# Performance work log

Hardware: AMD Instinct MI355X
Metric: run time of the kernel (lower is better)

## Reference

```python
"""Bidirectional hybrid encoder trunk: DEPTH parallel-branch residual layers plus a final RMSNorm.

Each layer: h = RMSNorm(x); ONE combined input projection of h whose columns are split among
  branch A: HGRN2 gated linear recurrence with state expansion (8 heads, 128x128 state per head),
            one forward and one backward chunkwise scan with separate forget gates and lower bounds,
            summed, per-head RMSNorm, times a SiLU gate path;
  branch B: chunked spatial gating unit (gMLP), u * (W_s v + b) with a full (bidirectional) 128x128
            position-mixing matrix per channel group over chunks of 128 positions, times a SiLU gate path;
  two per-channel sigmoid merge gates computed from h.
Branches are projected to D_MODEL, merged as sigmoid(g_A)*P_A(y_A) + sigmoid(g_B)*P_B(y_B), passed
through ONE output projection and added to the residual stream.

Input  x: (BATCH, SEQ, D_MODEL) float32.  Output: (BATCH, SEQ, D_MODEL).
"""
import jax, jax.numpy as jnp
from jax import lax

D_MODEL = 1024
BATCH = 8
SEQ = 4096
DEPTH = 4

HGRN_KDIM = 128
HGRN_VDIM = 128
HGRN_HEADS = D_MODEL // HGRN_KDIM
HGRN_WIDTH = HGRN_HEADS * HGRN_KDIM
GLA_CHUNK = 64
SG_CHUNK = 128
SG_GROUP_CH = 128
SG_GROUPS = D_MODEL // SG_GROUP_CH
SG_WIDTH = SG_GROUPS * SG_GROUP_CH
IN_SPLITS = (HGRN_WIDTH, HGRN_WIDTH, HGRN_WIDTH, HGRN_WIDTH, HGRN_WIDTH,
             SG_WIDTH, SG_WIDTH, SG_WIDTH, D_MODEL, D_MODEL)
IN_WIDTH = 5 * HGRN_WIDTH + 3 * SG_WIDTH + 2 * D_MODEL
RMS_EPS = 1e-6
LN_EPS = 1e-5
LB_FLOOR = 1e-20


def _rmsnorm(x, w, eps=RMS_EPS):
    xf = x.astype(jnp.float32)
    y = xf * lax.rsqrt(jnp.mean(xf * xf, axis=-1, keepdims=True) + eps)
    return (y * w.astype(jnp.float32)).astype(x.dtype)


def _layernorm(x, w, b, eps=LN_EPS):
    xf = x.astype(jnp.float32)
    mu = jnp.mean(xf, axis=-1, keepdims=True)
    var = jnp.mean(jnp.square(xf - mu), axis=-1, keepdims=True)
    y = (xf - mu) * lax.rsqrt(var + eps)
    return (y * w.astype(jnp.float32) + b.astype(jnp.float32)).astype(x.dtype)


def _gla_chunked(q, k, v, log_f):
    """S_t = diag(f_t) S_{t-1} + k_t v_t^T ; o_t = S_t^T q_t, chunkwise.
    q, k, log_f: (B, H, S, dk); v: (B, H, S, dv); returns (B, H, S, dv)."""
    b, h, s, dk = q.shape
    dv = v.shape[-1]
    n = s // GLA_CHUNK

    def to_chunks(t):
        return jnp.moveaxis(t.reshape(b, h, n, GLA_CHUNK, t.shape[-1]), 2, 0)

    qc, kc, vc = to_chunks(q), to_chunks(k), to_chunks(v)
    gc = jnp.cumsum(to_chunks(log_f), axis=-2)
    mask = jnp.tril(jnp.ones((GLA_CHUNK, GLA_CHUNK), dtype=bool))[:, :, None]

    def step(state, xs):
        qb, kb, vb, gb = xs
        diff = gb[..., :, None, :] - gb[..., None, :, :]
        decay = jnp.where(mask, jnp.exp(jnp.where(mask, diff, 0.0)), 0.0)
        attn = jnp.einsum('bhtd,bhsd,bhtsd->bhts', qb, kb, decay)
        o = jnp.einsum('bhts,bhsv->bhtv', attn, vb)
        o = o + jnp.einsum('bhtd,bhdv->bhtv', qb * jnp.exp(gb), state)
        g_last = gb[..., -1:, :]
        k_dec = kb * jnp.exp(g_last - gb)
        state = state * jnp.exp(g_last[..., 0, :])[..., None] + jnp.einsum('bhsd,bhsv->bhdv', k_dec, vb)
        return state, o

    state0 = jnp.zeros((b, h, dk, dv), jnp.float32)
    _, outs = lax.scan(step, state0, (qc, kc, vc, gc))
    return jnp.moveaxis(outs, 0, 2).reshape(b, h, s, dv)


def _hgrn2_forget(f_raw, lb):
    """f = lb + (1 - lb) * sigmoid(z); returns (k = 1 - f, log f) in float32."""
    z = f_raw.astype(jnp.float32)
    k = (1.0 - lb) * jax.nn.sigmoid(-z)
    log_f = jnp.logaddexp(jnp.log(jnp.maximum(lb, LB_FLOOR)),
                          jnp.log1p(-lb) + jax.nn.log_sigmoid(z))
    return k, log_f


def _hgrn2_branch(q_raw, ffwd_raw, fbwd_raw, i_raw, g_raw, lb_fwd, lb_bwd, gnorm_w):
    """Bidirectional HGRN2 with output group norm and SiLU gate. Inputs (B,S,HGRN_WIDTH)."""
    b, s, _ = q_raw.shape

    def heads(t):
        return t.reshape(b, s, HGRN_HEADS, -1).transpose(0, 2, 1, 3).astype(jnp.float32)

    def flip(t):
        return jnp.flip(t, axis=2)

    q = heads(jax.nn.silu(q_raw)) * (HGRN_KDIM ** -0.5)
    v = heads(i_raw)
    k_f, g_f = _hgrn2_forget(ffwd_raw, lb_fwd)
    k_b, g_b = _hgrn2_forget(fbwd_raw, lb_bwd)
    o_fwd = _gla_chunked(q, heads(k_f), v, heads(g_f))
    o_bwd = flip(_gla_chunked(flip(q), flip(heads(k_b)), flip(v), flip(heads(g_b))))
    o = (o_fwd + o_bwd).transpose(0, 2, 1, 3)
    o = _rmsnorm(o, gnorm_w).reshape(b, s, HGRN_HEADS * HGRN_VDIM)
    return (o * jax.nn.silu(g_raw.astype(jnp.float32))).astype(q_raw.dtype)


def _spatial_gating_branch(u_raw, v_raw, g_raw, ln_w, ln_b, w_s, b_s):
    """gMLP spatial gating over chunks of SG_CHUNK positions, per channel group, with SiLU gate."""
    b, s, _ = u_raw.shape
    u = jax.nn.gelu(u_raw)
    v = _layernorm(jax.nn.gelu(v_raw), ln_w, ln_b)
    vc = v.reshape(b, s // SG_CHUNK, SG_CHUNK, SG_GROUPS, SG_GROUP_CH)
    mixed = jnp.einsum('gts,bnsgc->bntgc', w_s, vc) + b_s.T[None, None, :, :, None]
    return u * mixed.reshape(b, s, SG_WIDTH) * jax.nn.silu(g_raw)


def setup_inputs(seed: int = 0) -> dict:
    key = jax.random.key(seed)
    ks = jax.random.split(key, 16)
    f32 = jnp.float32
    x = jax.random.normal(ks[0], (BATCH, SEQ, D_MODEL), f32)
    norm_w = 1.0 + 0.05 * jax.random.normal(ks[1], (DEPTH, D_MODEL), f32)
    w_in = jax.random.normal(ks[2], (DEPTH, D_MODEL, IN_WIDTH), f32) * D_MODEL ** -0.5
    lower_bounds = 0.1 * jax.random.normal(ks[3], (DEPTH, 2, HGRN_WIDTH), f32)
    gnorm_w = 1.0 + 0.05 * jax.random.normal(ks[4], (DEPTH, HGRN_VDIM), f32)
    ln_w = 1.0 + 0.05 * jax.random.normal(ks[5], (DEPTH, SG_WIDTH), f32)
    ln_b = 0.02 * jax.random.normal(ks[6], (DEPTH, SG_WIDTH), f32)
    w_s = jax.random.normal(ks[7], (DEPTH, SG_GROUPS, SG_CHUNK, SG_CHUNK), f32) * SG_CHUNK ** -0.5
    b_s = 1.0 + 0.1 * jax.random.normal(ks[8], (DEPTH, SG_GROUPS, SG_CHUNK), f32)
    w_proj_a = jax.random.normal(ks[9], (DEPTH, HGRN_WIDTH, D_MODEL), f32) * HGRN_WIDTH ** -0.5
    w_proj_b = jax.random.normal(ks[10], (DEPTH, SG_WIDTH, D_MODEL), f32) * SG_WIDTH ** -0.5
    w_out = jax.random.normal(ks[11], (DEPTH, D_MODEL, D_MODEL), f32) * D_MODEL ** -0.5
    final_norm_w = 1.0 + 0.05 * jax.random.normal(ks[12], (D_MODEL,), f32)
    return {"x": x, "norm_w": norm_w, "w_in": w_in, "lower_bounds": lower_bounds,
            "gnorm_w": gnorm_w, "ln_w": ln_w, "ln_b": ln_b, "w_s": w_s, "b_s": b_s,
            "w_proj_a": w_proj_a, "w_proj_b": w_proj_b, "w_out": w_out,
            "final_norm_w": final_norm_w}


def reference(x, norm_w, w_in, lower_bounds, gnorm_w, ln_w, ln_b, w_s, b_s,
              w_proj_a, w_proj_b, w_out, final_norm_w):
    lb = jax.nn.softmax(lower_bounds.astype(jnp.float32), axis=0)
    lb = jnp.cumsum(lb, axis=0) - lb[0]
    split_points = []
    acc = 0
    for size in IN_SPLITS[:-1]:
        acc += size
        split_points.append(acc)
    for layer in range(DEPTH):
        h = _rmsnorm(x, norm_w[layer])
        proj = jnp.einsum('bsd,de->bse', h, w_in[layer])
        (q_raw, ffwd_raw, fbwd_raw, i_raw, ga_raw,
         u_raw, v_raw, gb_raw, ma_raw, mb_raw) = jnp.split(proj, split_points, axis=-1)
        y_a = _hgrn2_branch(q_raw, ffwd_raw, fbwd_raw, i_raw, ga_raw,
                            lb[layer, 0], lb[layer, 1], gnorm_w[layer])
        y_b = _spatial_gating_branch(u_raw, v_raw, gb_raw, ln_w[layer], ln_b[layer],
                                     w_s[layer], b_s[layer])
        merged = (jax.nn.sigmoid(ma_raw) * jnp.einsum('bsw,wd->bsd', y_a, w_proj_a[layer])
                  + jax.nn.sigmoid(mb_raw) * jnp.einsum('bsw,wd->bsd', y_b, w_proj_b[layer]))
        x = x + jnp.einsum('bsd,de->bse', merged, w_out[layer])
    return _rmsnorm(x, final_norm_w)
```

## Files before the change

### kernel.hip

```cpp
#include <hip/hip_runtime.h>
#include <hip/hip_cooperative_groups.h>
#include <cstdio>
namespace cg = cooperative_groups;

#define LAS __attribute__((address_space(3)))
#define DI __device__ __forceinline__
typedef unsigned short bf16_t;
typedef short bf16x8 __attribute__((ext_vector_type(8)));
typedef float f32x4 __attribute__((ext_vector_type(4)));
typedef float f32x2 __attribute__((ext_vector_type(2)));
typedef float f32x16 __attribute__((ext_vector_type(16)));
typedef unsigned u32x4 __attribute__((ext_vector_type(4)));
typedef unsigned u32x2 __attribute__((ext_vector_type(2)));
typedef __bf16 bf16v2 __attribute__((ext_vector_type(2)));

constexpr int D = 1024, SEQ = 4096, MH = 16384, M_ALL = 32768, DEPTH = 4, NIN = 10240;
constexpr int LDS_BYTES = 147456;
constexpr float LOG2E = 1.4426950408889634f;
constexpr size_t ARR = (size_t)MH * D;

constexpr size_t WS_WIN = 1ull << 20;
constexpr size_t WS_WA = WS_WIN + (size_t)NIN * D * 2;
constexpr size_t WS_WB = WS_WA + (size_t)D * D * 2;
constexpr size_t WS_WO = WS_WB + (size_t)D * D * 2;
constexpr size_t WS_H = WS_WO + (size_t)D * D * 2;
constexpr size_t WS_OUT9 = WS_H + (size_t)M_ALL * D * 2;
constexpr size_t WS_OF = WS_OUT9 + 9 * ARR * 2;
constexpr size_t WS_X = WS_OF + 2 * ARR * 2;
constexpr size_t WS_AC = WS_X + (size_t)64 * 64 * 16384 * 2;
constexpr size_t WS_ST = WS_AC + (size_t)64 * 64 * 128 * 4;
constexpr size_t WS_LBT = WS_ST + (size_t)MH * 8;
constexpr size_t WS_END = WS_LBT + 4096 * 4;

DI unsigned pk2(float lo, float hi) { f32x2 v = {lo, hi}; bf16v2 r = __builtin_convertvector(v, bf16v2); return __builtin_bit_cast(unsigned, r); }
DI float bflo(unsigned w) { return __uint_as_float(w << 16); }
DI float bfhi(unsigned w) { return __uint_as_float(w & 0xffff0000u); }
DI float fexp2(float x) { return __builtin_amdgcn_exp2f(x); }
DI float frcp(float x) { return __builtin_amdgcn_rcpf(x); }
DI float sigmoidf_(float x) { return frcp(1.0f + fexp2(-x * LOG2E)); }
DI float siluf_(float x) { return x * sigmoidf_(x); }
DI float geluf_(float x) { const float t = x + 0.044715f * x * x * x; return x * frcp(1.0f + fexp2(-2.3022082f * t)); }
DI float wave_sum(float v) {
#pragma unroll
    for (int o = 1; o < 64; o <<= 1) v += __shfl_xor(v, o);
    return v;
}
#define LDS_WAIT() asm volatile("s_waitcnt lgkmcnt(0)" ::: "memory")
template <int CTRL, int ROWMASK, bool BC> DI float dpp_f(float x) { return __int_as_float(__builtin_amdgcn_update_dpp(0, __float_as_int(x), CTRL, ROWMASK, 0xf, BC)); }
DI int opaque_tid() { int t = threadIdx.x; asm volatile("" : "+v"(t)); return t; }


#define XB_TMO      128
#define XB_XCNT(j)  (256  + 64 * (j))
// ... 292 lines not shown
        const float rstd = rsqrtf(wave_sum(s) * (1.0f / D) + 1e-6f);
        u32x2* o8 = (u32x2*)(h + (size_t)m * D) + lane;
#pragma unroll
        for (int j = 0; j < 4; ++j) { u32x2 o; o.x = pk2(v[j].x * rstd * wv[j].x, v[j].y * rstd * wv[j].y); o.y = pk2(v[j].z * rstd * wv[j].z, v[j].w * rstd * wv[j].w); o8[64 * j] = o; }
    }
}
DI void phase_final(float* x, const float* w, int nrows, int G) {
    const int tid_ = opaque_tid(); const int lane = tid_ & 63, wave = __builtin_amdgcn_readfirstlane(tid_ >> 6);
    const int gw = blockIdx.x * 8 + wave, NGW = G * 8;
    f32x4 wv[4];
#pragma unroll
    for (int j = 0; j < 4; ++j) wv[j] = ((const f32x4*)w)[lane + 64 * j];
    for (int m = gw; m < nrows; m += NGW) {
        f32x4* xr = (f32x4*)(x + (size_t)m * D) + lane; f32x4 v[4]; float s = 0.f;
#pragma unroll
        for (int j = 0; j < 4; ++j) { v[j] = xr[64 * j]; s += (v[j].x * v[j].x + v[j].y * v[j].y) + (v[j].z * v[j].z + v[j].w * v[j].w); }
        const float rstd = rsqrtf(wave_sum(s) * (1.0f / D) + 1e-6f);
#pragma unroll
        for (int j = 0; j < 4; ++j) xr[64 * j] = v[j] * rstd * wv[j];
    }
}
#define MFMA32(a, b, c) __builtin_amdgcn_mfma_f32_32x32x16_bf16((a), (b), (c), 0, 0, 0)
struct S1Regs { u32x4 q0, q1, z0, z1, v0, v1; };
DI void s1_load(S1Regs& R, const bf16_t* Q, const bf16_t* Z, const bf16_t* Iv, int it, int tid) {
    const int c = it & 63, dir = (it >> 6) & 1, h = (it >> 7) & 7, b = it >> 10, j = tid >> 3, cg = tid & 7;
    const size_t off = ((size_t)b * SEQ + c * 64 + (dir ? 63 - j : j)) * D + h * 128 + 16 * cg;
    const bf16_t* zp = Z + (size_t)dir * ARR;
    R.q0 = *(const u32x4*)(Q + off); R.q1 = *(const u32x4*)(Q + off + 8);
    R.z0 = *(const u32x4*)(zp + off); R.z1 = *(const u32x4*)(zp + off + 8);
    R.v0 = *(const u32x4*)(Iv + off); R.v1 = *(const u32x4*)(Iv + off + 8);
}
DI void phase_s1(LAS unsigned char* lds, const bf16_t* Q, bf16_t* Z, const bf16_t* Iv, bf16_t* O, bf16_t* X, float* AC, const float* LBT, int G) {
    const int tid = opaque_tid(), lane = tid & 63, wave = __builtin_amdgcn_readfirstlane(tid >> 6);
    const int r = lane & 31, hh = lane >> 5, j8 = tid >> 3, cg8 = tid & 7;
    LAS bf16_t* TQ = (LAS bf16_t*)(lds);
    LAS bf16_t* TV = (LAS bf16_t*)(lds + 17408);
    LAS bf16_t* TZ = (LAS bf16_t*)(lds + 34816);
    LAS bf16_t* QS = (LAS bf16_t*)(lds + 52224);
    LAS bf16_t* KS = (LAS bf16_t*)(lds + 69632);
    LAS bf16_t* KHT = (LAS bf16_t*)(lds + 87040);
    LAS bf16_t* VT = (LAS bf16_t*)(lds + 105472);
    LAS bf16_t* PS = (LAS bf16_t*)(lds + 123904);
    LAS bf16_t* DS = TQ;
    S1Regs R;
    int it = blockIdx.x;
    if (it < 4096) s1_load(R, Q, Z, Iv, it, tid);
    __syncthreads();
    for (; it < 4096; it += G) {
        const int c = it & 63, dir = (it >> 6) & 1, h = (it >> 7) & 7, b = it >> 10, seq = (b * 8 + h) * 2 + dir;
        const size_t rowbase = (size_t)b * SEQ + c * 64;
        *(LAS u32x4*)(TQ + j8 * 136 + 16 * cg8) = R.q0; *(LAS u32x4*)(TQ + j8 * 136 + 16 * cg8 + 8) = R.q1;
        *(LAS u32x4*)(TZ + j8 * 136 + 16 * cg8) = R.z0; *(LAS u32x4*)(TZ + j8 * 136 + 16 * cg8 + 8) = R.z1;
        *(LAS u32x4*)(TV + j8 * 136 + 16 * cg8) = R.v0; *(LAS u32x4*)(TV + j8 * 136 + 16 * cg8 + 8) = R.v1;
        __syncthreads();
        {
            const float* lp = LBT + dir * 2048 + h * 128 + 16 * wave;
            const u32x4 z0 = *(const LAS u32x4*)(TZ + lane * 136 + 16 * wave), z1 = *(const LAS u32x4*)(TZ + lane * 136 + 16 * wave + 8);
            const u32x4 q0 = *(const LAS u32x4*)(TQ + lane * 136 + 16 * wave), q1 = *(const LAS u32x4*)(TQ + lane * 136 + 16 * wave + 8);
            const u32x4 v0 = *(const LAS u32x4*)(TV + lane * 136 + 16 * wave), v1 = *(const LAS u32x4*)(TV + lane * 136 + 16 * wave + 8);
            const unsigned zw[8] = {z0.x, z0.y, z0.z, z0.w, z1.x, z1.y, z1.z, z1.w};
            const unsigned qw[8] = {q0.x, q0.y, q0.z, q0.w, q1.x, q1.y, q1.z, q1.w};
            const unsigned vw[8] = {v0.x, v0.y, v0.z, v0.w, v1.x, v1.y, v1.z, v1.w};
            float kk[16], gg[16], lbv[16], omv[16];
#pragma unroll
            for (int i = 0; i < 16; ++i) { lbv[i] = lp[i]; omv[i] = lp[1024 + i]; }
            if (it + G < 4096) s1_load(R, Q, Z, Iv, it + G, tid);
#pragma unroll
            for (int i = 0; i < 16; ++i) { const unsigned w = zw[i >> 1]; float z = (i & 1) ? bfhi(w) : bflo(w); z = __builtin_amdgcn_fmed3f(z, -30.f, 30.f);
                const float e = fexp2(-z * LOG2E), sg = frcp(1.0f + e); const float om = omv[i];
                kk[i] = om * e * sg; gg[i] = __builtin_amdgcn_logf(lbv[i] + om * sg); }
#pragma unroll
            for (int i = 0; i < 16; ++i) {
                float x = gg[i];
                x += dpp_f<0x111, 0xf, true>(x); x += dpp_f<0x112, 0xf, true>(x); x += dpp_f<0x114, 0xf, true>(x); x += dpp_f<0x118, 0xf, true>(x);
                x += dpp_f<0x142, 0xa, false>(x); x += dpp_f<0x143, 0xc, false>(x);
                gg[i] = x; }
            unsigned qo[8], ko[8], kh[8], qh[8];
            float a16[16];
#pragma unroll
            for (int w = 0; w < 8; ++w) {
                float qt_[2], kt_[2], kh_[2], qh_[2];
#pragma unroll
                for (int e2 = 0; e2 < 2; ++e2) { const int i = 2 * w + e2; const float qf = e2 ? bfhi(qw[w]) : bflo(qw[w]);
                    const float Rr = __int_as_float(__builtin_amdgcn_readlane(__float_as_int(gg[i]), 31)), G63 = __int_as_float(__builtin_amdgcn_readlane(__float_as_int(gg[i]), 63));
                    const float dq = gg[i] - Rr;
                    qt_[e2] = qf * fexp2(fminf(dq, 100.f)); kt_[e2] = kk[i] * fexp2(fminf(-dq, 100.f));
                    a16[i] = fexp2(gg[i]); kh_[e2] = kk[i] * fexp2(G63 - gg[i]); qh_[e2] = qf * a16[i]; }
                qo[w] = pk2(qt_[0], qt_[1]); ko[w] = pk2(kt_[0], kt_[1]); kh[w] = pk2(kh_[0], kh_[1]); qh[w] = pk2(qh_[0], qh_[1]);
            }
            *(LAS u32x4*)(QS + lane * 136 + 16 * wave) = (u32x4){qo[0], qo[1], qo[2], qo[3]}; *(LAS u32x4*)(QS + lane * 136 + 16 * wave + 8) = (u32x4){qo[4], qo[5], qo[6], qo[7]};
            *(LAS u32x4*)(KS + lane * 136 + 16 * wave) = (u32x4){ko[0], ko[1], ko[2], ko[3]}; *(LAS u32x4*)(KS + lane * 136 + 16 * wave + 8) = (u32x4){ko[4], ko[5], ko[6], ko[7]};
            *(LAS u32x4*)(TZ + lane * 136 + 16 * wave) = (u32x4){qh[0], qh[1], qh[2], qh[3]}; *(LAS u32x4*)(TZ + lane * 136 + 16 * wave + 8) = (u32x4){qh[4], qh[5], qh[6], qh[7]};
#pragma unroll
            for (int w = 0; w < 8; ++w) {
                KHT[(16 * wave + 2 * w) * 72 + lane] = (bf16_t)(kh[w] & 0xffffu); KHT[(16 * wave + 2 * w + 1) * 72 + lane] = (bf16_t)(kh[w] >> 16);
                VT[(16 * wave + 2 * w) * 72 + lane] = (bf16_t)(vw[w] & 0xffffu); VT[(16 * wave + 2 * w + 1) * 72 + lane] = (bf16_t)(vw[w] >> 16);
            }
            if (lane == 63) { float* ap = AC + ((size_t)seq * 64 + c) * 128 + 16 * wave;
#pragma unroll
                for (int q4 = 0; q4 < 4; ++q4) *(f32x4*)(ap + 4 * q4) = (f32x4){a16[4 * q4], a16[4 * q4 + 1], a16[4 * q4 + 2], a16[4 * q4 + 3]}; }
        }
        __syncthreads();
        {
            if (wave < 3) {
                const int tm = (wave == 2) ? 1 : 0, tn = (wave == 0) ? 0 : 1;
                f32x16 acc;
#pragma unroll
                for (int i = 0; i < 16; ++i) acc[i] = 0.f;
#pragma unroll
                for (int ks = 0; ks < 8; ++ks) { const bf16x8 a = *(const LAS bf16x8*)(KS + (32 * tm + r) * 136 + 16 * ks + 8 * hh), bb = *(const LAS bf16x8*)(QS + (32 * tn + r) * 136 + 16 * ks + 8 * hh); acc = MFMA32(a, bb, acc); }
                const int t = 32 * tn + r;
#pragma unroll
                for (int g = 0; g < 4; ++g) { const int s0 = 32 * tm + 8 * g + 4 * hh;
                    const float p0 = (s0 + 0 <= t) ? acc[4 * g + 0] : 0.f, p1 = (s0 + 1 <= t) ? acc[4 * g + 1] : 0.f, p2 = (s0 + 2 <= t) ? acc[4 * g + 2] : 0.f, p3 = (s0 + 3 <= t) ? acc[4 * g + 3] : 0.f;
                    *(LAS u32x2*)(PS + t * 72 + s0) = (u32x2){pk2(p0, p1), pk2(p2, p3)}; }
            }
            const int nd = (wave < 3) ? 1 : ((wave < 6) ? 3 : 2);
            for (int k = 0; k < nd; ++k) {
                const int tile = (wave < 3) ? 13 + wave : (wave - 3) + 5 * k;
                const int dt = tile >> 2, vt = tile & 3;
                f32x16 acc;
#pragma unroll
                for (int i = 0; i < 16; ++i) acc[i] = 0.f;
#pragma unroll
                for (int ks = 0; ks < 4; ++ks) { const bf16x8 a = *(const LAS bf16x8*)(KHT + (32 * dt + r) * 72 + 16 * ks + 8 * hh), bb = *(const LAS bf16x8*)(VT + (32 * vt + r) * 72 + 16 * ks + 8 * hh); acc = MFMA32(a, bb, acc); }
                LAS bf16_t* xp = DS + (32 * vt + r) * 136 + 32 * dt + 4 * hh;
#pragma unroll
                for (int g = 0; g < 4; ++g) *(LAS u32x2*)(xp + 8 * g) = (u32x2){pk2(acc[4 * g], acc[4 * g + 1]), pk2(acc[4 * g + 2], acc[4 * g + 3])};
            }
            {
                bf16_t* zp = Z + (size_t)dir * ARR + (rowbase + (dir ? 63 - j8 : j8)) * D + h * 128 + 16 * cg8;
                *(u32x4*)zp = *(const LAS u32x4*)(TZ + j8 * 136 + 16 * cg8); *(u32x4*)(zp + 8) = *(const LAS u32x4*)(TZ + j8 * 136 + 16 * cg8 + 8);
            }
        }
        __syncthreads();
        {
            const int vt = wave & 3, tn = wave >> 2;
            f32x16 acc;
#pragma unroll
            for (int i = 0; i < 16; ++i) acc[i] = 0.f;
#pragma unroll
            for (int ks = 0; ks < 4; ++ks) { if (ks < 2 * (tn + 1)) { const bf16x8 a = *(const LAS bf16x8*)(VT + (32 * vt + r) * 72 + 16 * ks + 8 * hh), bb = *(const LAS bf16x8*)(PS + (32 * tn + r) * 72 + 16 * ks + 8 * hh); acc = MFMA32(a, bb, acc); } }
            LAS bf16_t* op = QS + (32 * tn + r) * 136 + 32 * vt + 4 * hh;
#pragma unroll
            for (int g = 0; g < 4; ++g) *(LAS u32x2*)(op + 8 * g) = (u32x2){pk2(acc[4 * g], acc[4 * g + 1]), pk2(acc[4 * g + 2], acc[4 * g + 3])};
            bf16_t* xb = X + ((size_t)seq * 64 + c) * 16384;
#pragma unroll
            for (int k = 0; k < 4; ++k) { const int id = tid + 512 * k, v = id >> 4, sg = id & 15; *(u32x4*)(xb + v * 128 + 8 * sg) = *(const LAS u32x4*)(DS + v * 136 + 8 * sg); }
        }
        __syncthreads();
        {
            bf16_t* op = O + (size_t)dir * ARR + (rowbase + (dir ? 63 - j8 : j8)) * D + h * 128 + 16 * cg8;
            *(u32x4*)op = *(const LAS u32x4*)(QS + j8 * 136 + 16 * cg8); *(u32x4*)(op + 8) = *(const LAS u32x4*)(QS + j8 * 136 + 16 * cg8 + 8);
        }
    }
}
DI void phase_lnstats(const bf16_t* GV, f32x2* STATS, int G) {
    const int tid_ = opaque_tid(); const int lane = tid_ & 63, wave = __builtin_amdgcn_readfirstlane(tid_ >> 6);
    const int gw = blockIdx.x * 8 + wave, NGW = G * 8;
    for (int m = gw; m < MH; m += NGW) {
        const bf16_t* p = GV + (size_t)m * D + 16 * lane;
        const u32x4 a0 = *(const u32x4*)p, a1 = *(const u32x4*)(p + 8);
        const unsigned aw[8] = {a0.x, a0.y, a0.z, a0.w, a1.x, a1.y, a1.z, a1.w};
        float s1 = 0.f, s2 = 0.f;
#pragma unroll
        for (int w = 0; w < 8; ++w) { const float x0 = bflo(aw[w]), x1 = bfhi(aw[w]); s1 += x0 + x1; s2 += x0 * x0 + x1 * x1; }
        s1 = wave_sum(s1); s2 = wave_sum(s2);
        const float mean = s1 * (1.0f / D), var = fmaxf(s2 * (1.0f / D) - mean * mean, 0.f);
        if (lane == 0) STATS[m] = (f32x2){mean, rsqrtf(var + 1e-5f)};
    }
}
DI void phase_s2(bf16_t* X, const float* AC, int G) {
    const int tid = opaque_tid();
    for (int gid = blockIdx.x * 512 + tid; gid < 64 * 2048; gid += G * 512) {
        const int seq = gid >> 11, e = gid & 2047, d0 = (e & 15) * 8, dir = seq & 1;
        bf16_t* xp = X + (size_t)seq * 64 * 16384 + (size_t)(e >> 4) * 128 + d0;
        const float* ap = AC + (size_t)seq * 64 * 128 + d0;
        float S[8];
#pragma unroll
        for (int i = 0; i < 8; ++i) S[i] = 0.f;
        for (int st = 0; st < 64; st += 4) {
            u32x4 dv[4]; f32x4 a0[4], a1[4];
#pragma unroll
            for (int u = 0; u < 4; ++u) { const int c = dir ? 63 - (st + u) : st + u; dv[u] = *(const u32x4*)(xp + (size_t)c * 16384); a0[u] = *(const f32x4*)(ap + c * 128); a1[u] = *(const f32x4*)(ap + c * 128 + 4); }
#pragma unroll
            for (int u = 0; u < 4; ++u) { const int c = dir ? 63 - (st + u) : st + u;
                *(u32x4*)(xp + (size_t)c * 16384) = (u32x4){pk2(S[0], S[1]), pk2(S[2], S[3]), pk2(S[4], S[5]), pk2(S[6], S[7])};
                S[0] = a0[u].x * S[0] + bflo(dv[u].x); S[1] = a0[u].y * S[1] + bfhi(dv[u].x); S[2] = a0[u].z * S[2] + bflo(dv[u].y); S[3] = a0[u].w * S[3] + bfhi(dv[u].y);
                S[4] = a1[u].x * S[4] + bflo(dv[u].z); S[5] = a1[u].y * S[5] + bfhi(dv[u].z); S[6] = a1[u].z * S[6] + bflo(dv[u].w); S[7] = a1[u].w * S[7] + bfhi(dv[u].w); }
        }
    }
}
struct S3Regs { u32x4 x[8], q[8]; };
DI void s3_load(S3Regs& R, const bf16_t* QH, const bf16_t* X, int it, int dir, int ts, int vt, int lane) {
    const int c = it & 63, h = (it >> 6) & 7, b = it >> 9;
    const bf16_t* xp = X + ((size_t)((b * 8 + h) * 2 + dir) * 64 + c) * 16384 + (size_t)(32 * vt) * 128 + 8 * lane;
    const bf16_t* qp = QH + (size_t)dir * ARR + ((size_t)b * SEQ + c * 64 + 32 * ts + (lane >> 4)) * D + h * 128 + 8 * (lane & 15);
#pragma unroll
    for (int k = 0; k < 8; ++k) { R.x[k] = *(const u32x4*)(xp + 512 * k); R.q[k] = *(const u32x4*)(qp + (size_t)(4 * k) * D); }
}
DI void phase_s3(LAS unsigned char* lds, const bf16_t* QH, const bf16_t* O, const bf16_t* X, const bf16_t* SGA, const float* gw_, bf16_t* YA, int G) {
    const int tid = opaque_tid(), lane = tid & 63, wave = __builtin_amdgcn_readfirstlane(tid >> 6);
    const int r = lane & 31, hh = lane >> 5, ts = wave >> 2, vt = wave & 3;
    LAS bf16_t* XW = (LAS bf16_t*)(lds + wave * 17408);
    LAS bf16_t* QW = XW + 32 * 136;
    LAS float* SS = (LAS float*)(lds + 8 * 17408);
    S3Regs R;
    int it = blockIdx.x;
    if (it < 2048) s3_load(R, QH, X, it, 0, ts, vt, lane);
    __syncthreads();
    for (; it < 2048; it += G) {
        const int c = it & 63, h = (it >> 6) & 7, b = it >> 9;
        const size_t row = (size_t)b * SEQ + c * 64 + 32 * ts + r;
        const size_t ooff = row * D + h * 128 + 32 * vt + 4 * hh;
        u32x2 ef[4], eb[4], es[4];
        f32x16 acc;
#pragma unroll
        for (int i = 0; i < 16; ++i) acc[i] = 0.f;
#pragma unroll
// ... 103 lines not shown
            phase_rms_bf16(xin, a.in[1] + l * D, Hb, M_ALL, G);
            if (blk == 0) {
                float* LBT = (float*)(ws + WS_LBT);
                for (int i = threadIdx.x; i < 2048; i += 512) { const float* lp = a.in[3] + i;
                    const float v0 = lp[0], v1 = lp[2048], v2 = lp[4096], v3 = lp[6144], mx = fmaxf(fmaxf(v0, v1), fmaxf(v2, v3));
                    const float e0 = __expf(v0 - mx), e1 = __expf(v1 - mx), e2 = __expf(v2 - mx), e3 = __expf(v3 - mx);
                    float lb = 0.f; if (l >= 1) lb += e1; if (l >= 2) lb += e2; if (l >= 3) lb += e3;
                    lb = lb / (e0 + e1 + e2 + e3);
                    LBT[(i >> 10) * 2048 + (i & 1023)] = fmaxf(lb, 1e-20f); LBT[(i >> 10) * 2048 + 1024 + (i & 1023)] = 1.0f - lb; }
            }
            continue;
        }
        const int hf = (rr - 1) / 6, k = (rr - 1) % 6;
        bf16_t* Hh = Hb + (size_t)hf * ARR;
        if (k == 0) {
            pg8::Gemm g{Hh, Hh, (const bf16_t*)(ws + WS_WIN), (const bf16_t*)(ws + WS_WIN), D};
            pg8::Order S; S.init(MH, NIN, G, blk, 0);
            EpiInProj E{out9};
            pg8::gemm_phase<EpiInProj>(lds, g, S, E);
        } else if (k == 1) {
            phase_lnstats(GVb, STb, G);
            phase_s1(lds, Qb, ZFb, Ib, OFb, Xb, ACb, (const float*)(ws + WS_LBT), G);
        } else if (k == 2) {
            phase_s2(Xb, ACb, G);
            phase_spatial(lds, GVb, UGb, STb, a.in[5] + l * D, a.in[6] + l * D, a.in[7] + (size_t)l * 8 * 128 * 128, a.in[8] + l * 8 * 128, G);
        } else if (k == 3) {
            phase_s3(lds, ZFb, OFb, Xb, SGAb, a.in[4] + l * 128, Hh, G);
        } else if (k == 4) {
            pg8::Gemm g{Hh, UGb, (const bf16_t*)(ws + WS_WA), (const bf16_t*)(ws + WS_WB), D};
            pg8::Order S; S.init(MH, D, G, blk, 1);
            EpiProjAB E{SMAb, SMBb, MGb};
            pg8::gemm_phase<EpiProjAB>(lds, g, S, E);
        } else {
            pg8::Gemm g{MGb, MGb, (const bf16_t*)(ws + WS_WO), (const bf16_t*)(ws + WS_WO), D};
            pg8::Order S; S.init(MH, D, G, blk, 0);
            EpiResid E{xin + (size_t)hf * ARR, a.out + (size_t)hf * ARR};
            pg8::gemm_phase<EpiResid>(lds, g, S, E);
        }
    }
}


extern "C" void kernel_launch(void* const* d_in, const int* in_sizes, int n_in, void* d_out, int out_size, void* d_ws, size_t ws_size, hipStream_t stream) {
    static int grid = 0;
    if (grid == 0) {
        if (n_in != 13 || ws_size < WS_END) { fprintf(stderr, "kernel_launch: unexpected inputs (n_in %d, ws %zu, need %zu)\n", n_in, ws_size, (size_t)WS_END); grid = -1; return; }
        int dev = 0, cus = 0, per_cu = 0;
        hipGetDevice(&dev); hipDeviceGetAttribute(&cus, hipDeviceAttributeMultiprocessorCount, dev);
// ... 15 lines not shown
```

Before: 6.675 ms.

## Process HGRN2 scan in 128-row super-chunks to halve inter-chunk state traffic

The intra-chunk stage of the gated recurrence now handles two 64-row sub-chunks per work item and folds the first sub-chunk's state contribution and cross-sub-chunk attention block into the second. Only one 128x128 state delta is written per 128 positions, which halves the chunk-state buffer and the work of the sequential inter-chunk scan. It also alternates the order of the scan and spatial-gating phases across blocks to balance load. In exchange it uses more LDS per block (raising the LDS allocation), adds extra decay-rescaling math, and puts more serial work in each iteration.

```diff
diff --git a/kernel.hip b/kernel.hip
--- a/kernel.hip
+++ b/kernel.hip
@@ -15,7 +15,7 @@
 typedef __bf16 bf16v2 __attribute__((ext_vector_type(2)));
 
 constexpr int D = 1024, SEQ = 4096, MH = 16384, M_ALL = 32768, DEPTH = 4, NIN = 10240;
-constexpr int LDS_BYTES = 147456;
+constexpr int LDS_BYTES = 163840;
 constexpr float LOG2E = 1.4426950408889634f;
 constexpr size_t ARR = (size_t)MH * D;
 
@@ -27,8 +27,8 @@
 constexpr size_t WS_OUT9 = WS_H + (size_t)M_ALL * D * 2;
 constexpr size_t WS_OF = WS_OUT9 + 9 * ARR * 2;
 constexpr size_t WS_X = WS_OF + 2 * ARR * 2;
-constexpr size_t WS_AC = WS_X + (size_t)64 * 64 * 16384 * 2;
-constexpr size_t WS_ST = WS_AC + (size_t)64 * 64 * 128 * 4;
+constexpr size_t WS_AC = WS_X + (size_t)64 * 32 * 16384 * 2;
+constexpr size_t WS_ST = WS_AC + (size_t)64 * 32 * 128 * 4;
 constexpr size_t WS_LBT = WS_ST + (size_t)MH * 8;
 constexpr size_t WS_END = WS_LBT + 4096 * 4;
 
@@ -367,10 +367,13 @@
 }
 #define MFMA32(a, b, c) __builtin_amdgcn_mfma_f32_32x32x16_bf16((a), (b), (c), 0, 0, 0)
 struct S1Regs { u32x4 q0, q1, z0, z1, v0, v1; };
-DI void s1_load(S1Regs& R, const bf16_t* Q, const bf16_t* Z, const bf16_t* Iv, int it, int tid) {
-    const int c = it & 63, dir = (it >> 6) & 1, h = (it >> 7) & 7, b = it >> 10, j = tid >> 3, cg = tid & 7;
-    const size_t off = ((size_t)b * SEQ + c * 64 + (dir ? 63 - j : j)) * D + h * 128 + 16 * cg;
-    const bf16_t* zp = Z + (size_t)dir * ARR;
+DI size_t s1_rowoff(int it, int sub, int j) {
+    const int sc = it & 31, dir = (it >> 5) & 1, h = (it >> 6) & 7, b = it >> 9, p = 64 * sub + j;
+    return ((size_t)b * SEQ + sc * 128 + (dir ? 127 - p : p)) * D + h * 128;
+}
+DI void s1_load(S1Regs& R, const bf16_t* Q, const bf16_t* Z, const bf16_t* Iv, int it, int sub, int tid) {
+    const size_t off = s1_rowoff(it, sub, tid >> 3) + 16 * (tid & 7);
+    const bf16_t* zp = Z + (size_t)((it >> 5) & 1) * ARR;
     R.q0 = *(const u32x4*)(Q + off); R.q1 = *(const u32x4*)(Q + off + 8);
     R.z0 = *(const u32x4*)(zp + off); R.z1 = *(const u32x4*)(zp + off + 8);
     R.v0 = *(const u32x4*)(Iv + off); R.v1 = *(const u32x4*)(Iv + off + 8);
@@ -382,121 +385,167 @@
     LAS bf16_t* TV = (LAS bf16_t*)(lds + 17408);
     LAS bf16_t* TZ = (LAS bf16_t*)(lds + 34816);
     LAS bf16_t* QS = (LAS bf16_t*)(lds + 52224);
-    LAS bf16_t* KS = (LAS bf16_t*)(lds + 69632);
-    LAS bf16_t* KHT = (LAS bf16_t*)(lds + 87040);
-    LAS bf16_t* VT = (LAS bf16_t*)(lds + 105472);
-    LAS bf16_t* PS = (LAS bf16_t*)(lds + 123904);
-    LAS bf16_t* DS = TQ;
+    LAS bf16_t* KSA = (LAS bf16_t*)(lds + 69632);
+    LAS bf16_t* KSB = (LAS bf16_t*)(lds + 87040);
+    LAS bf16_t* KHT = (LAS bf16_t*)(lds + 104448);
+    LAS bf16_t* VT = (LAS bf16_t*)(lds + 122880);
+    LAS float* TA = (LAS float*)(lds + 157696);
+    LAS float* AA = TA + 128;
+    LAS float* AB = TA + 256;
+    LAS bf16_t* PS = TV;
     S1Regs R;
     int it = blockIdx.x;
-    if (it < 4096) s1_load(R, Q, Z, Iv, it, tid);
+    if (it < 2048) s1_load(R, Q, Z, Iv, it, 0, tid);
     __syncthreads();
-    for (; it < 4096; it += G) {
-        const int c = it & 63, dir = (it >> 6) & 1, h = (it >> 7) & 7, b = it >> 10, seq = (b * 8 + h) * 2 + dir;
-        const size_t rowbase = (size_t)b * SEQ + c * 64;
-        *(LAS u32x4*)(TQ + j8 * 136 + 16 * cg8) = R.q0; *(LAS u32x4*)(TQ + j8 * 136 + 16 * cg8 + 8) = R.q1;
-        *(LAS u32x4*)(TZ + j8 * 136 + 16 * cg8) = R.z0; *(LAS u32x4*)(TZ + j8 * 136 + 16 * cg8 + 8) = R.z1;
-        *(LAS u32x4*)(TV + j8 * 136 + 16 * cg8) = R.v0; *(LAS u32x4*)(TV + j8 * 136 + 16 * cg8 + 8) = R.v1;
-        __syncthreads();
-        {
-            const float* lp = LBT + dir * 2048 + h * 128 + 16 * wave;
-            const u32x4 z0 = *(const LAS u32x4*)(TZ + lane * 136 + 16 * wave), z1 = *(const LAS u32x4*)(TZ + lane * 136 + 16 * wave + 8);
-            const u32x4 q0 = *(const LAS u32x4*)(TQ + lane * 136 + 16 * wave), q1 = *(const LAS u32x4*)(TQ + lane * 136 + 16 * wave + 8);
-            const u32x4 v0 = *(const LAS u32x4*)(TV + lane * 136 + 16 * wave), v1 = *(const LAS u32x4*)(TV + lane * 136 + 16 * wave + 8);
-            const unsigned zw[8] = {z0.x, z0.y, z0.z, z0.w, z1.x, z1.y, z1.z, z1.w};
-            const unsigned qw[8] = {q0.x, q0.y, q0.z, q0.w, q1.x, q1.y, q1.z, q1.w};
-            const unsigned vw[8] = {v0.x, v0.y, v0.z, v0.w, v1.x, v1.y, v1.z, v1.w};
-            float kk[16], gg[16], lbv[16], omv[16];
-#pragma unroll
-            for (int i = 0; i < 16; ++i) { lbv[i] = lp[i]; omv[i] = lp[1024 + i]; }
-            if (it + G < 4096) s1_load(R, Q, Z, Iv, it + G, tid);
-#pragma unroll
-            for (int i = 0; i < 16; ++i) { const unsigned w = zw[i >> 1]; float z = (i & 1) ? bfhi(w) : bflo(w); z = __builtin_amdgcn_fmed3f(z, -30.f, 30.f);
-                const float e = fexp2(-z * LOG2E), sg = frcp(1.0f + e); const float om = omv[i];
-                kk[i] = om * e * sg; gg[i] = __builtin_amdgcn_logf(lbv[i] + om * sg); }
-#pragma unroll
-            for (int i = 0; i < 16; ++i) {
-                float x = gg[i];
-                x += dpp_f<0x111, 0xf, true>(x); x += dpp_f<0x112, 0xf, true>(x); x += dpp_f<0x114, 0xf, true>(x); x += dpp_f<0x118, 0xf, true>(x);
-                x += dpp_f<0x142, 0xa, false>(x); x += dpp_f<0x143, 0xc, false>(x);
-                gg[i] = x; }
-            unsigned qo[8], ko[8], kh[8], qh[8];
-            float a16[16];
-#pragma unroll
-            for (int w = 0; w < 8; ++w) {
-                float qt_[2], kt_[2], kh_[2], qh_[2];
-#pragma unroll
-                for (int e2 = 0; e2 < 2; ++e2) { const int i = 2 * w + e2; const float qf = e2 ? bfhi(qw[w]) : bflo(qw[w]);
-                    const float Rr = __int_as_float(__builtin_amdgcn_readlane(__float_as_int(gg[i]), 31)), G63 = __int_as_float(__builtin_amdgcn_readlane(__float_as_int(gg[i]), 63));
-                    const float dq = gg[i] - Rr;
-                    qt_[e2] = qf * fexp2(fminf(dq, 100.f)); kt_[e2] = kk[i] * fexp2(fminf(-dq, 100.f));
-                    a16[i] = fexp2(gg[i]); kh_[e2] = kk[i] * fexp2(G63 - gg[i]); qh_[e2] = qf * a16[i]; }
-                qo[w] = pk2(qt_[0], qt_[1]); ko[w] = pk2(kt_[0], kt_[1]); kh[w] = pk2(kh_[0], kh_[1]); qh[w] = pk2(qh_[0], qh_[1]);
+    for (; it < 2048; it += G) {
+        const int sc = it & 31, dir = (it >> 5) & 1, h = (it >> 6) & 7, b = it >> 9, seq = (b * 8 + h) * 2 + dir;
+        f32x16 DA[2];
+#pragma unroll
+        for (int sub = 0; sub < 2; ++sub) {
+            *(LAS u32x4*)(TQ + j8 * 136 + 16 * cg8) = R.q0; *(LAS u32x4*)(TQ + j8 * 136 + 16 * cg8 + 8) = R.q1;
+            *(LAS u32x4*)(TZ + j8 * 136 + 16 * cg8) = R.z0; *(LAS u32x4*)(TZ + j8 * 136 + 16 * cg8 + 8) = R.z1;
+            *(LAS u32x4*)(TV + j8 * 136 + 16 * cg8) = R.v0; *(LAS u32x4*)(TV + j8 * 136 + 16 * cg8 + 8) = R.v1;
+            __syncthreads();
+            {
+                const float* lp = LBT + dir * 2048 + h * 128 + 16 * wave;
+                const u32x4 z0 = *(const LAS u32x4*)(TZ + lane * 136 + 16 * wave), z1 = *(const LAS u32x4*)(TZ + lane * 136 + 16 * wave + 8);
+                const u32x4 q0 = *(const LAS u32x4*)(TQ + lane * 136 + 16 * wave), q1 = *(const LAS u32x4*)(TQ + lane * 136 + 16 * wave + 8);
+                const u32x4 v0 = *(const LAS u32x4*)(TV + lane * 136 + 16 * wave), v1 = *(const LAS u32x4*)(TV + lane * 136 + 16 * wave + 8);
+                const unsigned zw[8] = {z0.x, z0.y, z0.z, z0.w, z1.x, z1.y, z1.z, z1.w};
+                const unsigned qw[8] = {q0.x, q0.y, q0.z, q0.w, q1.x, q1.y, q1.z, q1.w};
+                const unsigned vw[8] = {v0.x, v0.y, v0.z, v0.w, v1.x, v1.y, v1.z, v1.w};
+                float kk[16], gg[16], lbv[16], omv[16];
+#pragma unroll
+                for (int i = 0; i < 16; ++i) { lbv[i] = lp[i]; omv[i] = lp[1024 + i]; }
+                if (sub == 0) s1_load(R, Q, Z, Iv, it, 1, tid); else if (it + G < 2048) s1_load(R, Q, Z, Iv, it + G, 0, tid);
+#pragma unroll
+                for (int i = 0; i < 16; ++i) { const unsigned w = zw[i >> 1]; float z = (i & 1) ? bfhi(w) : bflo(w); z = __builtin_amdgcn_fmed3f(z, -30.f, 30.f);
+                    const float e = fexp2(-z * LOG2E), sg = frcp(1.0f + e); const float om = omv[i];
+                    kk[i] = om * e * sg; gg[i] = __builtin_amdgcn_logf(lbv[i] + om * sg); }
+#pragma unroll
+                for (int i = 0; i < 16; ++i) {
+                    float x = gg[i];
+                    x += dpp_f<0x111, 0xf, true>(x); x += dpp_f<0x112, 0xf, true>(x); x += dpp_f<0x114, 0xf, true>(x); x += dpp_f<0x118, 0xf, true>(x);
+                    x += dpp_f<0x142, 0xa, false>(x); x += dpp_f<0x143, 0xc, false>(x);
+                    gg[i] = x; }
+                float aa[16], ta[16];
+                if (sub == 1) {
+#pragma unroll
+                    for (int q4 = 0; q4 < 4; ++q4) { const f32x4 a4 = *(const LAS f32x4*)(AA + 16 * wave + 4 * q4), t4 = *(const LAS f32x4*)(TA + 16 * wave + 4 * q4);
+                        aa[4 * q4] = a4.x; aa[4 * q4 + 1] = a4.y; aa[4 * q4 + 2] = a4.z; aa[4 * q4 + 3] = a4.w; ta[4 * q4] = t4.x; ta[4 * q4 + 1] = t4.y; ta[4 * q4 + 2] = t4.z; ta[4 * q4 + 3] = t4.w; }
+                }
+                unsigned qo[8], ko[8], kh[8], qh[8];
+                float a16[16], t16[16], f16_[16];
+#pragma unroll
+                for (int w = 0; w < 8; ++w) {
+                    float qt_[2], kt_[2], kh_[2], qh_[2];
+#pragma unroll
+                    for (int e2 = 0; e2 < 2; ++e2) { const int i = 2 * w + e2; const float qf = e2 ? bfhi(qw[w]) : bflo(qw[w]);
+                        const float Rr = __int_as_float(__builtin_amdgcn_readlane(__float_as_int(gg[i]), 31)), G63 = __int_as_float(__builtin_amdgcn_readlane(__float_as_int(gg[i]), 63));
+                        const float dq = gg[i] - Rr;
+                        qt_[e2] = qf * fexp2(fminf(dq, 100.f)); kt_[e2] = kk[i] * fexp2(fminf(-dq, 100.f));
+                        a16[i] = fexp2(gg[i]); kh_[e2] = kk[i] * fexp2(G63 - gg[i]); t16[i] = gg[i] - Rr;
+                        if (sub == 0) { qh_[e2] = qf * a16[i]; } else { qh_[e2] = qf * a16[i] * aa[i]; f16_[i] = fexp2(Rr + ta[i]); } }
+                    qo[w] = pk2(qt_[0], qt_[1]); ko[w] = pk2(kt_[0], kt_[1]); kh[w] = pk2(kh_[0], kh_[1]); qh[w] = pk2(qh_[0], qh_[1]);
+                }
+                LAS bf16_t* KSx = (sub == 0) ? KSA : KSB;
+                *(LAS u32x4*)(QS + lane * 136 + 16 * wave) = (u32x4){qo[0], qo[1], qo[2], qo[3]}; *(LAS u32x4*)(QS + lane * 136 + 16 * wave + 8) = (u32x4){qo[4], qo[5], qo[6], qo[7]};
+                *(LAS u32x4*)(KSx + lane * 136 + 16 * wave) = (u32x4){ko[0], ko[1], ko[2], ko[3]}; *(LAS u32x4*)(KSx + lane * 136 + 16 * wave + 8) = (u32x4){ko[4], ko[5], ko[6], ko[7]};
+                *(LAS u32x4*)(TZ + lane * 136 + 16 * wave) = (u32x4){qh[0], qh[1], qh[2], qh[3]}; *(LAS u32x4*)(TZ + lane * 136 + 16 * wave + 8) = (u32x4){qh[4], qh[5], qh[6], qh[7]};
+#pragma unroll
+                for (int w = 0; w < 8; ++w) {
+                    KHT[(16 * wave + 2 * w) * 72 + lane] = (bf16_t)(kh[w] & 0xffffu); KHT[(16 * wave + 2 * w + 1) * 72 + lane] = (bf16_t)(kh[w] >> 16);
+                    VT[(16 * wave + 2 * w) * 136 + 64 * sub + lane] = (bf16_t)(vw[w] & 0xffffu); VT[(16 * wave + 2 * w + 1) * 136 + 64 * sub + lane] = (bf16_t)(vw[w] >> 16);
+                }
+                if (sub == 0) {
+                    if (lane == 63) {
+#pragma unroll
+                        for (int q4 = 0; q4 < 4; ++q4) { *(LAS f32x4*)(TA + 16 * wave + 4 * q4) = (f32x4){t16[4 * q4], t16[4 * q4 + 1], t16[4 * q4 + 2], t16[4 * q4 + 3]};
+                            *(LAS f32x4*)(AA + 16 * wave + 4 * q4) = (f32x4){a16[4 * q4], a16[4 * q4 + 1], a16[4 * q4 + 2], a16[4 * q4 + 3]}; }
+                    }
+                } else {
+                    const u32x4 k0 = *(const LAS u32x4*)(KSA + lane * 136 + 16 * wave), k1 = *(const LAS u32x4*)(KSA + lane * 136 + 16 * wave + 8);
+                    const unsigned kw[8] = {k0.x, k0.y, k0.z, k0.w, k1.x, k1.y, k1.z, k1.w}; unsigned kn[8];
+#pragma unroll
+                    for (int w = 0; w < 8; ++w) kn[w] = pk2(bflo(kw[w]) * f16_[2 * w], bfhi(kw[w]) * f16_[2 * w + 1]);
+                    *(LAS u32x4*)(KSA + lane * 136 + 16 * wave) = (u32x4){kn[0], kn[1], kn[2], kn[3]}; *(LAS u32x4*)(KSA + lane * 136 + 16 * wave + 8) = (u32x4){kn[4], kn[5], kn[6], kn[7]};
+                    if (lane == 63) { float* ap = AC + ((size_t)seq * 32 + sc) * 128 + 16 * wave;
+#pragma unroll
+                        for (int q4 = 0; q4 < 4; ++q4) { *(LAS f32x4*)(AB + 16 * wave + 4 * q4) = (f32x4){a16[4 * q4], a16[4 * q4 + 1], a16[4 * q4 + 2], a16[4 * q4 + 3]};
+                            *(f32x4*)(ap + 4 * q4) = (f32x4){a16[4 * q4] * aa[4 * q4], a16[4 * q4 + 1] * aa[4 * q4 + 1], a16[4 * q4 + 2] * aa[4 * q4 + 2], a16[4 * q4 + 3] * aa[4 * q4 + 3]}; } }
+                }
             }
-            *(LAS u32x4*)(QS + lane * 136 + 16 * wave) = (u32x4){qo[0], qo[1], qo[2], qo[3]}; *(LAS u32x4*)(QS + lane * 136 + 16 * wave + 8) = (u32x4){qo[4], qo[5], qo[6], qo[7]};
-            *(LAS u32x4*)(KS + lane * 136 + 16 * wave) = (u32x4){ko[0], ko[1], ko[2], ko[3]}; *(LAS u32x4*)(KS + lane * 136 + 16 * wave + 8) = (u32x4){ko[4], ko[5], ko[6], ko[7]};
-            *(LAS u32x4*)(TZ + lane * 136 + 16 * wave) = (u32x4){qh[0], qh[1], qh[2], qh[3]}; *(LAS u32x4*)(TZ + lane * 136 + 16 * wave + 8) = (u32x4){qh[4], qh[5], qh[6], qh[7]};
-#pragma unroll
-            for (int w = 0; w < 8; ++w) {
-                KHT[(16 * wave + 2 * w) * 72 + lane] = (bf16_t)(kh[w] & 0xffffu); KHT[(16 * wave + 2 * w + 1) * 72 + lane] = (bf16_t)(kh[w] >> 16);
-                VT[(16 * wave + 2 * w) * 72 + lane] = (bf16_t)(vw[w] & 0xffffu); VT[(16 * wave + 2 * w + 1) * 72 + lane] = (bf16_t)(vw[w] >> 16);
+            __syncthreads();
+            {
+                LAS bf16_t* KSx = (sub == 0) ? KSA : KSB;
+                if (wave < 3) {
+                    const int tm = (wave == 2) ? 1 : 0, tn = (wave == 0) ? 0 : 1;
+                    f32x16 acc;
+#pragma unroll
+                    for (int i = 0; i < 16; ++i) acc[i] = 0.f;
+#pragma unroll
+                    for (int ks = 0; ks < 8; ++ks) { const bf16x8 a = *(const LAS bf16x8*)(KSx + (32 * tm + r) * 136 + 16 * ks + 8 * hh), bb = *(const LAS bf16x8*)(QS + (32 * tn + r) * 136 + 16 * ks + 8 * hh); acc = MFMA32(a, bb, acc); }
+                    const int t = 32 * tn + r;
+#pragma unroll
+                    for (int g = 0; g < 4; ++g) { const int s0 = 32 * tm + 8 * g + 4 * hh;
+                        const float p0 = (s0 + 0 <= t) ? acc[4 * g + 0] : 0.f, p1 = (s0 + 1 <= t) ? acc[4 * g + 1] : 0.f, p2 = (s0 + 2 <= t) ? acc[4 * g + 2] : 0.f, p3 = (s0 + 3 <= t) ? acc[4 * g + 3] : 0.f;
+                        *(LAS u32x2*)(PS + t * 136 + 64 * sub + s0) = (u32x2){pk2(p0, p1), pk2(p2, p3)}; }
+                } else if (sub == 1 && wave < 7) {
+                    const int tm = (wave - 3) >> 1, tn = (wave - 3) & 1;
+                    f32x16 acc;
+#pragma unroll
+                    for (int i = 0; i < 16; ++i) acc[i] = 0.f;
+#pragma unroll
+                    for (int ks = 0; ks < 8; ++ks) { const bf16x8 a = *(const LAS bf16x8*)(KSA + (32 * tm + r) * 136 + 16 * ks + 8 * hh), bb = *(const LAS bf16x8*)(QS + (32 * tn + r) * 136 + 16 * ks + 8 * hh); acc = MFMA32(a, bb, acc); }
+                    const int t = 32 * tn + r;
+#pragma unroll
+                    for (int g = 0; g < 4; ++g) { const int s0 = 32 * tm + 8 * g + 4 * hh;
+                        *(LAS u32x2*)(PS + t * 136 + s0) = (u32x2){pk2(acc[4 * g], acc[4 * g + 1]), pk2(acc[4 * g + 2], acc[4 * g + 3])}; }
+                }
+#pragma unroll
+                for (int k = 0; k < 2; ++k) {
+                    const int vt = wave >> 1, dt = 2 * (wave & 1) + k;
+                    f32x16 acc;
+                    if (sub == 0) {
+#pragma unroll
+                        for (int i = 0; i < 16; ++i) acc[i] = 0.f;
+                    } else { const float ab = AB[32 * dt + r];
+#pragma unroll
+                        for (int i = 0; i < 16; ++i) acc[i] = DA[k][i] * ab; }
+#pragma unroll
+                    for (int ks = 0; ks < 4; ++ks) { const bf16x8 a = *(const LAS bf16x8*)(VT + (32 * vt + r) * 136 + 64 * sub + 16 * ks + 8 * hh), bb = *(const LAS bf16x8*)(KHT + (32 * dt + r) * 72 + 16 * ks + 8 * hh); acc = MFMA32(a, bb, acc); }
+                    if (sub == 0) DA[k] = acc;
+                    else { bf16_t* xp = X + ((size_t)seq * 32 + sc) * 16384 + (size_t)(32 * vt + 4 * hh) * 128 + 32 * dt + r;
+#pragma unroll
+                        for (int i = 0; i < 16; i += 2) { const unsigned p = pk2(acc[i], acc[i + 1]); const int v0 = (i & 3) + 8 * (i >> 2);
+                            xp[(size_t)v0 * 128] = (bf16_t)(p & 0xffffu); xp[(size_t)(v0 + 1) * 128] = (bf16_t)(p >> 16); } }
+                }
+                {
+                    bf16_t* zp = Z + (size_t)dir * ARR + s1_rowoff(it, sub, j8) + 16 * cg8;
+                    *(u32x4*)zp = *(const LAS u32x4*)(TZ + j8 * 136 + 16 * cg8); *(u32x4*)(zp + 8) = *(const LAS u32x4*)(TZ + j8 * 136 + 16 * cg8 + 8);
+                }
             }
-            if (lane == 63) { float* ap = AC + ((size_t)seq * 64 + c) * 128 + 16 * wave;
-#pragma unroll
-                for (int q4 = 0; q4 < 4; ++q4) *(f32x4*)(ap + 4 * q4) = (f32x4){a16[4 * q4], a16[4 * q4 + 1], a16[4 * q4 + 2], a16[4 * q4 + 3]}; }
-        }
-        __syncthreads();
-        {
-            if (wave < 3) {
-                const int tm = (wave == 2) ? 1 : 0, tn = (wave == 0) ? 0 : 1;
+            __syncthreads();
+            {
+                const int vt = wave & 3, tn = wave >> 2;
                 f32x16 acc;
 #pragma unroll
                 for (int i = 0; i < 16; ++i) acc[i] = 0.f;
-#pragma unroll
-                for (int ks = 0; ks < 8; ++ks) { const bf16x8 a = *(const LAS bf16x8*)(KS + (32 * tm + r) * 136 + 16 * ks + 8 * hh), bb = *(const LAS bf16x8*)(QS + (32 * tn + r) * 136 + 16 * ks + 8 * hh); acc = MFMA32(a, bb, acc); }
-                const int t = 32 * tn + r;
-#pragma unroll
-                for (int g = 0; g < 4; ++g) { const int s0 = 32 * tm + 8 * g + 4 * hh;
-                    const float p0 = (s0 + 0 <= t) ? acc[4 * g + 0] : 0.f, p1 = (s0 + 1 <= t) ? acc[4 * g + 1] : 0.f, p2 = (s0 + 2 <= t) ? acc[4 * g + 2] : 0.f, p3 = (s0 + 3 <= t) ? acc[4 * g + 3] : 0.f;
-                    *(LAS u32x2*)(PS + t * 72 + s0) = (u32x2){pk2(p0, p1), pk2(p2, p3)}; }
+                if (sub == 1) {
+#pragma unroll
+                    for (int ks = 0; ks < 4; ++ks) { const bf16x8 a = *(const LAS bf16x8*)(VT + (32 * vt + r) * 136 + 16 * ks + 8 * hh), bb = *(const LAS bf16x8*)(PS + (32 * tn + r) * 136 + 16 * ks + 8 * hh); acc = MFMA32(a, bb, acc); }
+                }
+#pragma unroll
+                for (int ks = 0; ks < 4; ++ks) { if (ks < 2 * (tn + 1)) { const bf16x8 a = *(const LAS bf16x8*)(VT + (32 * vt + r) * 136 + 64 * sub + 16 * ks + 8 * hh), bb = *(const LAS bf16x8*)(PS + (32 * tn + r) * 136 + 64 * sub + 16 * ks + 8 * hh); acc = MFMA32(a, bb, acc); } }
+                LAS bf16_t* op = QS + (32 * tn + r) * 136 + 32 * vt + 4 * hh;
+#pragma unroll
+                for (int g = 0; g < 4; ++g) *(LAS u32x2*)(op + 8 * g) = (u32x2){pk2(acc[4 * g], acc[4 * g + 1]), pk2(acc[4 * g + 2], acc[4 * g + 3])};
             }
-            const int nd = (wave < 3) ? 1 : ((wave < 6) ? 3 : 2);
-            for (int k = 0; k < nd; ++k) {
-                const int tile = (wave < 3) ? 13 + wave : (wave - 3) + 5 * k;
-                const int dt = tile >> 2, vt = tile & 3;
-                f32x16 acc;
-#pragma unroll
-                for (int i = 0; i < 16; ++i) acc[i] = 0.f;
-#pragma unroll
-                for (int ks = 0; ks < 4; ++ks) { const bf16x8 a = *(const LAS bf16x8*)(KHT + (32 * dt + r) * 72 + 16 * ks + 8 * hh), bb = *(const LAS bf16x8*)(VT + (32 * vt + r) * 72 + 16 * ks + 8 * hh); acc = MFMA32(a, bb, acc); }
-                LAS bf16_t* xp = DS + (32 * vt + r) * 136 + 32 * dt + 4 * hh;
-#pragma unroll
-                for (int g = 0; g < 4; ++g) *(LAS u32x2*)(xp + 8 * g) = (u32x2){pk2(acc[4 * g], acc[4 * g + 1]), pk2(acc[4 * g + 2], acc[4 * g + 3])};
+            __syncthreads();
+            {
+                bf16_t* op = O + (size_t)dir * ARR + s1_rowoff(it, sub, j8) + 16 * cg8;
+                *(u32x4*)op = *(const LAS u32x4*)(QS + j8 * 136 + 16 * cg8); *(u32x4*)(op + 8) = *(const LAS u32x4*)(QS + j8 * 136 + 16 * cg8 + 8);
             }
-            {
-                bf16_t* zp = Z + (size_t)dir * ARR + (rowbase + (dir ? 63 - j8 : j8)) * D + h * 128 + 16 * cg8;
-                *(u32x4*)zp = *(const LAS u32x4*)(TZ + j8 * 136 + 16 * cg8); *(u32x4*)(zp + 8) = *(const LAS u32x4*)(TZ + j8 * 136 + 16 * cg8 + 8);
-            }
-        }
-        __syncthreads();
-        {
-            const int vt = wave & 3, tn = wave >> 2;
-            f32x16 acc;
-#pragma unroll
-            for (int i = 0; i < 16; ++i) acc[i] = 0.f;
-#pragma unroll
-            for (int ks = 0; ks < 4; ++ks) { if (ks < 2 * (tn + 1)) { const bf16x8 a = *(const LAS bf16x8*)(VT + (32 * vt + r) * 72 + 16 * ks + 8 * hh), bb = *(const LAS bf16x8*)(PS + (32 * tn + r) * 72 + 16 * ks + 8 * hh); acc = MFMA32(a, bb, acc); } }
-            LAS bf16_t* op = QS + (32 * tn + r) * 136 + 32 * vt + 4 * hh;
-#pragma unroll
-            for (int g = 0; g < 4; ++g) *(LAS u32x2*)(op + 8 * g) = (u32x2){pk2(acc[4 * g], acc[4 * g + 1]), pk2(acc[4 * g + 2], acc[4 * g + 3])};
-            bf16_t* xb = X + ((size_t)seq * 64 + c) * 16384;
-#pragma unroll
-            for (int k = 0; k < 4; ++k) { const int id = tid + 512 * k, v = id >> 4, sg = id & 15; *(u32x4*)(xb + v * 128 + 8 * sg) = *(const LAS u32x4*)(DS + v * 136 + 8 * sg); }
-        }
-        __syncthreads();
-        {
-            bf16_t* op = O + (size_t)dir * ARR + (rowbase + (dir ? 63 - j8 : j8)) * D + h * 128 + 16 * cg8;
-            *(u32x4*)op = *(const LAS u32x4*)(QS + j8 * 136 + 16 * cg8); *(u32x4*)(op + 8) = *(const LAS u32x4*)(QS + j8 * 136 + 16 * cg8 + 8);
         }
     }
 }
@@ -519,17 +568,17 @@
     const int tid = opaque_tid();
     for (int gid = blockIdx.x * 512 + tid; gid < 64 * 2048; gid += G * 512) {
         const int seq = gid >> 11, e = gid & 2047, d0 = (e & 15) * 8, dir = seq & 1;
-        bf16_t* xp = X + (size_t)seq * 64 * 16384 + (size_t)(e >> 4) * 128 + d0;
-        const float* ap = AC + (size_t)seq * 64 * 128 + d0;
+        bf16_t* xp = X + (size_t)seq * 32 * 16384 + (size_t)(e >> 4) * 128 + d0;
+        const float* ap = AC + (size_t)seq * 32 * 128 + d0;
         float S[8];
 #pragma unroll
         for (int i = 0; i < 8; ++i) S[i] = 0.f;
-        for (int st = 0; st < 64; st += 4) {
+        for (int st = 0; st < 32; st += 4) {
             u32x4 dv[4]; f32x4 a0[4], a1[4];
 #pragma unroll
-            for (int u = 0; u < 4; ++u) { const int c = dir ? 63 - (st + u) : st + u; dv[u] = *(const u32x4*)(xp + (size_t)c * 16384); a0[u] = *(const f32x4*)(ap + c * 128); a1[u] = *(const f32x4*)(ap + c * 128 + 4); }
-#pragma unroll
-            for (int u = 0; u < 4; ++u) { const int c = dir ? 63 - (st + u) : st + u;
+            for (int u = 0; u < 4; ++u) { const int c = dir ? 31 - (st + u) : st + u; dv[u] = *(const u32x4*)(xp + (size_t)c * 16384); a0[u] = *(const f32x4*)(ap + c * 128); a1[u] = *(const f32x4*)(ap + c * 128 + 4); }
+#pragma unroll
+            for (int u = 0; u < 4; ++u) { const int c = dir ? 31 - (st + u) : st + u;
                 *(u32x4*)(xp + (size_t)c * 16384) = (u32x4){pk2(S[0], S[1]), pk2(S[2], S[3]), pk2(S[4], S[5]), pk2(S[6], S[7])};
                 S[0] = a0[u].x * S[0] + bflo(dv[u].x); S[1] = a0[u].y * S[1] + bfhi(dv[u].x); S[2] = a0[u].z * S[2] + bflo(dv[u].y); S[3] = a0[u].w * S[3] + bfhi(dv[u].y);
                 S[4] = a1[u].x * S[4] + bflo(dv[u].z); S[5] = a1[u].y * S[5] + bfhi(dv[u].z); S[6] = a1[u].z * S[6] + bflo(dv[u].w); S[7] = a1[u].w * S[7] + bfhi(dv[u].w); }
@@ -539,7 +588,7 @@
 struct S3Regs { u32x4 x[8], q[8]; };
 DI void s3_load(S3Regs& R, const bf16_t* QH, const bf16_t* X, int it, int dir, int ts, int vt, int lane) {
     const int c = it & 63, h = (it >> 6) & 7, b = it >> 9;
-    const bf16_t* xp = X + ((size_t)((b * 8 + h) * 2 + dir) * 64 + c) * 16384 + (size_t)(32 * vt) * 128 + 8 * lane;
+    const bf16_t* xp = X + ((size_t)((b * 8 + h) * 2 + dir) * 32 + (c >> 1)) * 16384 + (size_t)(32 * vt) * 128 + 8 * lane;
     const bf16_t* qp = QH + (size_t)dir * ARR + ((size_t)b * SEQ + c * 64 + 32 * ts + (lane >> 4)) * D + h * 128 + 8 * (lane & 15);
 #pragma unroll
     for (int k = 0; k < 8; ++k) { R.x[k] = *(const u32x4*)(xp + 512 * k); R.q[k] = *(const u32x4*)(qp + (size_t)(4 * k) * D); }
@@ -689,8 +738,9 @@
             phase_lnstats(GVb, STb, G);
             phase_s1(lds, Qb, ZFb, Ib, OFb, Xb, ACb, (const float*)(ws + WS_LBT), G);
         } else if (k == 2) {
-            phase_s2(Xb, ACb, G);
+            if (blk & 1) phase_s2(Xb, ACb, G);
             phase_spatial(lds, GVb, UGb, STb, a.in[5] + l * D, a.in[6] + l * D, a.in[7] + (size_t)l * 8 * 128 * 128, a.in[8] + l * 8 * 128, G);
+            if (!(blk & 1)) phase_s2(Xb, ACb, G);
         } else if (k == 3) {
             phase_s3(lds, ZFb, OFb, Xb, SGAb, a.in[4] + l * 128, Hh, G);
         } else if (k == 4) {
```

After: 6.445 ms. -3.4%, faster.
